# Kernel tuning notes

Measured on AMD Instinct MI355X. Metric: run time of the kernel, lower is better.

## Reference

```python
"""Hybrid bidirectional encoder layer (Hymba-style parallel head groups) applied to two request batches with shared weights.

Inputs:  x_prompt (BATCH, SEQ, D_MODEL), x_sample (DEC_BATCH, DEC_SEQ, D_MODEL), per-layer weights stacked on a leading DEPTH axis.
Outputs: (y_prompt (BATCH, SEQ, D_MODEL), y_sample (DEC_BATCH, DEC_SEQ, D_MODEL)).

Per layer:
  h = RMSNorm(x); one combined input projection -> [q_A | k_A | v_A | q_B | k_B | v_B]
  mixer A: LongNet mixture of dilated sliding-window attentions, (window, dilation) in (128,1),(512,4),(2048,16),
           keys at offsets +-d, +-2d, ... up to window/2 on each side plus self, taken by stride; the three results are
           merged with weights proportional to their softmax denominators. QK-norm, ALiBi on true distance.
  mixer B: banded grouped-query attention, |t-s| <= 128, learned per-head sink logit, QK-norm, ALiBi.
  each mixer output is RMS-normalised, concatenated and passed through one output projection; residual add.
  channel mixer: RMSNorm -> up-projection (gate|value) -> centred depthwise conv (width 3) -> SiLU(gate)*value -> down; residual add.
"""
import jax, jax.numpy as jnp
from jax import lax
import numpy as np

D_MODEL = 1024
BATCH = 1
SEQ = 16384
DEPTH = 1
DEC_BATCH = 16
DEC_SEQ = 2048

HEAD_DIM = 64
N_HEADS_A = 8
N_HEADS_B = 8
N_KV_B = 2
WIDTH_A = N_HEADS_A * HEAD_DIM
WIDTH_B = N_HEADS_B * HEAD_DIM
KV_WIDTH_B = N_KV_B * HEAD_DIM
MIX_WIDTH = WIDTH_A + WIDTH_B
IN_WIDTH = 3 * WIDTH_A + WIDTH_B + 2 * KV_WIDTH_B
DILATED_CONFIGS = ((128, 1), (512, 4), (2048, 16))
WINDOW_B = 128
D_FF = 2816
CONV_WIDTH = 3
EPS = 1e-6
NEG_INF = -1e30


def alibi_slopes():
    n = N_HEADS_A + N_HEADS_B
    h = np.arange(1, n + 1, dtype=np.float32)
    s = np.exp2(-8.0 * h / n).astype(np.float32)
    return jnp.asarray(s[N_HEADS_B:]), jnp.asarray(s[:N_HEADS_B])


def rms_norm(x, g):
    xf = x.astype(jnp.float32)
    y = xf * lax.rsqrt(jnp.mean(xf * xf, axis=-1, keepdims=True) + EPS)
    return (y * g.astype(jnp.float32)).astype(x.dtype)


def banded_attention(q, k, v, key_valid, radius, dist_scale, slopes, sink=None):
    """Bidirectional banded attention with |offset| <= radius, computed in blocks of size radius.
    q: (N, L, G, R, dh); k, v: (N, L, G, dh); key_valid: (N, L) bool; slopes: (G, R);
    dist_scale converts offsets to true token distance for ALiBi; sink: (G, R) or None.
    Returns out (N, L, G, R, dh) float32 and log-denominator lse (N, L, G, R) float32."""
    n, L, G, R, dh = q.shape
    blk = radius
    nb = -(-L // blk)
    pad = nb * blk - L
    q = jnp.pad(q, ((0, 0), (0, pad), (0, 0), (0, 0), (0, 0)))
    kv_pad = ((0, 0), (blk, pad + blk), (0, 0), (0, 0))
    k = jnp.pad(k, kv_pad)
    v = jnp.pad(v, kv_pad)
    valid = jnp.pad(key_valid, ((0, 0), (blk, pad + blk)))

    def windows(a):
        a = a.reshape((n, nb + 2, blk) + a.shape[2:])
        return jnp.concatenate([a[:, :-2], a[:, 1:-1], a[:, 2:]], axis=2)

    kw, vw, mw = windows(k), windows(v), windows(valid)
    qb = q.reshape(n, nb, blk, G, R, dh)
    s = jnp.einsum('nbqgrd,nbkgd->nbgrqk', qb, kw).astype(jnp.float32) * (dh ** -0.5)
    rel = jnp.arange(3 * blk)[None, :] - blk - jnp.arange(blk)[:, None]
    dist = jnp.abs(rel).astype(jnp.float32) * dist_scale
    s = s - slopes.astype(jnp.float32)[:, :, None, None] * dist
    allowed = (jnp.abs(rel) <= radius)[None, None, None, None] & mw[:, :, None, None, None, :]
    s = jnp.where(allowed, s, NEG_INF)
    m = jnp.max(s, axis=-1)
    if sink is not None:
        sk = sink.astype(jnp.float32)[None, None, :, :, None]
        m = jnp.maximum(m, sk)
    p = jnp.exp(s - m[..., None])
    denom = jnp.sum(p, axis=-1)
    if sink is not None:
        denom = denom + jnp.exp(sk - m)
    o = jnp.einsum('nbgrqk,nbkgd->nbqgrd', p.astype(v.dtype), vw).astype(jnp.float32)
    denom_t = jnp.transpose(denom, (0, 1, 4, 2, 3))
    m_t = jnp.transpose(m, (0, 1, 4, 2, 3))
    o = o / denom_t[..., None]
    lse = m_t + jnp.log(denom_t)
    o = o.reshape(n, nb * blk, G, R, dh)[:, :L]
    lse = lse.reshape(n, nb * blk, G, R)[:, :L]
    return o, lse


def dilated_attention(q, k, v, slopes):
    """Mixture of dilated sliding windows. q, k, v: (B, S, H, dh); slopes: (H,). Returns (B, S, H, dh) float32."""
    b, S, H, dh = q.shape
    outs, lses = [], []
    for window, d in DILATED_CONFIGS:
        radius = window // (2 * d)
        Sd = -(-S // d) * d
        pad = ((0, 0), (0, Sd - S), (0, 0), (0, 0))

        def split(a):
            a = a.reshape((b, Sd // d, d) + a.shape[2:])
            a = jnp.swapaxes(a, 1, 2)
            return a.reshape((b * d, Sd // d) + a.shape[3:])

        def merge(a):
            a = a.reshape((b, d, Sd // d) + a.shape[2:])
            a = jnp.swapaxes(a, 1, 2)
            return a.reshape((b, Sd) + a.shape[3:])[:, :S]

        valid = jnp.broadcast_to(jnp.arange(Sd) < S, (b, Sd))
        qs = split(jnp.pad(q, pad))[:, :, :, None]
        ks = split(jnp.pad(k, pad))
        vs = split(jnp.pad(v, pad))
        o, lse = banded_attention(qs, ks, vs, split(valid), radius, float(d), slopes[:, None])
        outs.append(merge(o[:, :, :, 0]))
        lses.append(merge(lse[:, :, :, 0]))
    w = jax.nn.softmax(jnp.stack(lses, axis=0), axis=0)
    return jnp.sum(w[..., None] * jnp.stack(outs, axis=0), axis=0)


def encoder_layer(x, norm1, w_in, q_norm_a, k_norm_a, q_norm_b, k_norm_b, sink_b,
                  out_norm_a, out_norm_b, w_out, norm2, w_up, conv_w, conv_b, w_down):
    b, S, _ = x.shape
    slopes_a, slopes_b = alibi_slopes()
    h = rms_norm(x, norm1)
    proj = h @ w_in
    cuts = [WIDTH_A, 2 * WIDTH_A, 3 * WIDTH_A, 3 * WIDTH_A + WIDTH_B, 3 * WIDTH_A + WIDTH_B + KV_WIDTH_B]
    qa, ka, va, qb, kb, vb = jnp.split(proj, cuts, axis=-1)

    qa = rms_norm(qa.reshape(b, S, N_HEADS_A, HEAD_DIM), q_norm_a)
    ka = rms_norm(ka.reshape(b, S, N_HEADS_A, HEAD_DIM), k_norm_a)
    va = va.reshape(b, S, N_HEADS_A, HEAD_DIM)
    ya = dilated_attention(qa, ka, va, slopes_a).astype(x.dtype).reshape(b, S, WIDTH_A)

    rep = N_HEADS_B // N_KV_B
    qb = rms_norm(qb.reshape(b, S, N_KV_B, rep, HEAD_DIM), q_norm_b)
    kb = rms_norm(kb.reshape(b, S, N_KV_B, HEAD_DIM), k_norm_b)
    vb = vb.reshape(b, S, N_KV_B, HEAD_DIM)
    valid = jnp.ones((b, S), dtype=bool)
    yb, _ = banded_attention(qb, kb, vb, valid, WINDOW_B, 1.0,
                             slopes_b.reshape(N_KV_B, rep), sink_b.reshape(N_KV_B, rep))
    yb = yb.astype(x.dtype).reshape(b, S, WIDTH_B)

    y = jnp.concatenate([rms_norm(ya, out_norm_a), rms_norm(yb, out_norm_b)], axis=-1)
    x = x + y @ w_out

    u = rms_norm(x, norm2) @ w_up
    half = CONV_WIDTH // 2
    up = jnp.pad(u, ((0, 0), (half, half), (0, 0)))
    c = conv_b
    for j in range(CONV_WIDTH):
        c = c + up[:, j:j + S] * conv_w[j]
    gate, val = jnp.split(c, 2, axis=-1)
    return x + (jax.nn.silu(gate) * val) @ w_down


def setup_inputs(seed: int = 0) -> dict:
    key = jax.random.key(seed)
    ks = jax.random.split(key, 20)
    f32 = jnp.float32

    def nrm(k, shape, scale):
        return jax.random.normal(k, shape, f32) * scale

    def gain(k, shape):
        return 1.0 + 0.02 * jax.random.normal(k, shape, f32)

    return {
        'x_prompt': nrm(ks[0], (BATCH, SEQ, D_MODEL), 1.0),
        'x_sample': nrm(ks[1], (DEC_BATCH, DEC_SEQ, D_MODEL), 1.0),
        'norm1': gain(ks[2], (DEPTH, D_MODEL)),
        'w_in': nrm(ks[3], (DEPTH, D_MODEL, IN_WIDTH), D_MODEL ** -0.5),
        'q_norm_a': gain(ks[4], (DEPTH, HEAD_DIM)),
        'k_norm_a': gain(ks[5], (DEPTH, HEAD_DIM)),
        'q_norm_b': gain(ks[6], (DEPTH, HEAD_DIM)),
        'k_norm_b': gain(ks[7], (DEPTH, HEAD_DIM)),
        'sink_b': nrm(ks[8], (DEPTH, N_HEADS_B), 0.1),
        'out_norm_a': gain(ks[9], (DEPTH, WIDTH_A)),
        'out_norm_b': gain(ks[10], (DEPTH, WIDTH_B)),
        'w_out': nrm(ks[11], (DEPTH, MIX_WIDTH, D_MODEL), MIX_WIDTH ** -0.5),
        'norm2': gain(ks[12], (DEPTH, D_MODEL)),
        'w_up': nrm(ks[13], (DEPTH, D_MODEL, 2 * D_FF), D_MODEL ** -0.5),
        'conv_w': nrm(ks[14], (DEPTH, CONV_WIDTH, 2 * D_FF), CONV_WIDTH ** -0.5),
        'conv_b': nrm(ks[15], (DEPTH, 2 * D_FF), 0.02),
        'w_down': nrm(ks[16], (DEPTH, D_FF, D_MODEL), D_FF ** -0.5),
    }


def reference(x_prompt, x_sample, norm1, w_in, q_norm_a, k_norm_a, q_norm_b, k_norm_b, sink_b,
              out_norm_a, out_norm_b, w_out, norm2, w_up, conv_w, conv_b, w_down):
    y_prompt = x_prompt
    y_sample = x_sample
    for l in range(DEPTH):
        layer_args = (norm1[l], w_in[l], q_norm_a[l], k_norm_a[l], q_norm_b[l], k_norm_b[l], sink_b[l],
                      out_norm_a[l], out_norm_b[l], w_out[l], norm2[l], w_up[l], conv_w[l], conv_b[l], w_down[l])
        y_prompt = encoder_layer(y_prompt, *layer_args)
        y_sample = encoder_layer(y_sample, *layer_args)
    return (y_prompt, y_sample)
```

## Files before the change

kernel.hip:

```cpp
#include <hip/hip_runtime.h>
#include <hip/hip_cooperative_groups.h>
#include <cstdio>
#include <cstdint>
namespace cg = cooperative_groups;
namespace pg8 {
#define PG8_LAS __attribute__((address_space(3)))
typedef unsigned short bf16_t;
typedef short bf16x8 __attribute__((ext_vector_type(8)));
typedef float f32x4 __attribute__((ext_vector_type(4)));
typedef unsigned u32x4 __attribute__((ext_vector_type(4)));
constexpr int BM = 256, BK = 64, HALF = 128, HTB = HALF * BK * 2  , STAGE_BYTES = 8 * HTB, NXCD = 8, WGM = 8;

__host__ __device__ __forceinline__ int lds_byte(int r, int c) { const int st = (r >> 4) * 2 + (c >> 5), rr = r & 15, cc = c & 31, ob = rr * 64 + cc * 2; return st * 1024 + (ob ^ (((ob >> 9) & 1) << 5)); }
__host__ __device__ __forceinline__ void stage_rc(int b, int& R, int& C) { const int st = b / 1024, sb = b % 1024, swz = sb ^ (((sb >> 9) & 1) << 5); R = (st >> 1) * 16 + swz / 64; C = (st & 1) * 32 + (swz % 64) / 2; }
__host__ __device__ __forceinline__ int perm32(int rho) { const int n = rho >> 4, i = rho & 15; return 8 * (i >> 2) + 4 * n + (i & 3); }

struct Unit { int pm, pn; };
struct Gemm { const bf16_t* A; const bf16_t* Bt; int M, N, K; int a_tile_rows; };

struct StaticOrder {
    int nM, nN, nwg, G, c;
    __host__ __device__ void init(int M, int N, int G_, int c_) { nM = M / BM; nN = N / BM; nwg = nM * nN; G = G_; c = c_; }
    __host__ __device__ bool next(int i, Unit& u) const {
        const long L = (long)i * G + c; if (L >= nwg) return false;
        int wgid = (int)L; { const int q = nwg / NXCD, r = nwg % NXCD, xcd = wgid % NXCD, off = wgid / NXCD; wgid = (xcd < r ? xcd * (q + 1) : r * (q + 1) + (xcd - r) * q) + off; }
        const int nig = WGM * nN, gid = wgid / nig, fm = gid * WGM, gsz = (nM - fm) < WGM ? (nM - fm) : WGM;
        u.pm = fm + ((wgid % nig) % gsz); u.pn = (wgid % nig) / gsz; return true;
    }
    __device__ __forceinline__ void a_ready(const Unit&) const {}
    __device__ __forceinline__ void done(const Unit&) const {}
};

__device__ __forceinline__ unsigned cvt_pk_bf16(float lo, float hi) { unsigned r; asm volatile("v_cvt_pk_bf16_f32 %0, %1, %2" : "=v"(r) : "v"(lo), "v"(hi)); return r; }
typedef float f32x2 __attribute__((ext_vector_type(2))); typedef __bf16 bf16x2_t __attribute__((ext_vector_type(2)));
__device__ __forceinline__ unsigned cvtpk(float lo, float hi) { f32x2 v = {lo, hi}; bf16x2_t b = __builtin_convertvector(v, bf16x2_t); return __builtin_bit_cast(unsigned, b); }
constexpr int MTOK = 49152, MPROMPT = 16384, DMODEL = 1024, DFF_ = 2816;
__device__ __forceinline__ u32x4 pack8(const f32x4 a, const f32x4 b) { u32x4 w; w.x = cvtpk(a[0], a[1]); w.y = cvtpk(a[2], a[3]); w.z = cvtpk(b[0], b[1]); w.w = cvtpk(b[2], b[3]); return w; }

struct EpiProj {
    static constexpr bool PERM = true, AFTER_DRAIN = false;
    bf16_t* O; int ldc;
    __device__ __forceinline__ void operator()(f32x4 (&acc)[2][2][4][2], const Unit& u, int wr, int wc, int fr, int fq, int wid, int lane) const {
        const int row0 = u.pm * BM + wr * 64 + fr, col0 = u.pn * BM + wc * 32 + 8 * fq;
#pragma unroll
        for (int ai = 0; ai < 2; ++ai)
#pragma unroll
            for (int m = 0; m < 4; ++m) { bf16_t* rowp = O + (size_t)(row0 + ai * HALF + m * 16) * ldc + col0;
#pragma unroll
                for (int bj = 0; bj < 2; ++bj) *(u32x4*)(rowp + bj * HALF) = pack8(acc[ai][bj][m][0], acc[ai][bj][m][1]); }
    }
};
struct EpiOut {
    static constexpr bool PERM = true, AFTER_DRAIN = false;
    const float* xp; const float* xs; bf16_t* xb; float* ssq;
    __device__ __forceinline__ void operator()(f32x4 (&acc)[2][2][4][2], const Unit& u, int wr, int wc, int fr, int fq, int wid, int lane) const {
        const int col0 = u.pn * BM + wc * 32 + 8 * fq;
#pragma unroll
        for (int ai = 0; ai < 2; ++ai)
#pragma unroll
            for (int m = 0; m < 4; ++m) { const int gr = u.pm * BM + ai * HALF + wr * 64 + m * 16 + fr;
                const float* xr = (gr < MPROMPT ? xp + (size_t)gr * DMODEL : xs + (size_t)(gr - MPROMPT) * DMODEL) + col0;
                float s = 0.f;
#pragma unroll
                for (int bj = 0; bj < 2; ++bj) { f32x4 a = *(const f32x4*)(xr + bj * HALF), b = *(const f32x4*)(xr + bj * HALF + 4);
                    a += acc[ai][bj][m][0]; b += acc[ai][bj][m][1];
                    s += (a[0] * a[0] + a[1] * a[1]) + (a[2] * a[2] + a[3] * a[3]) + (b[0] * b[0] + b[1] * b[1]) + (b[2] * b[2] + b[3] * b[3]);
                    *(u32x4*)(xb + (size_t)gr * DMODEL + col0 + bj * HALF) = pack8(a, b); }
                s += __shfl_xor(s, 16); s += __shfl_xor(s, 32);
                if (fq == 0) unsafeAtomicAdd(ssq + gr, s);
                asm volatile("" ::: "memory"); }
    }
};
struct EpiDown {
    static constexpr bool PERM = true, AFTER_DRAIN = false;
    const bf16_t* xb; float* out;
    __device__ __forceinline__ void operator()(f32x4 (&acc)[2][2][4][2], const Unit& u, int wr, int wc, int fr, int fq, int wid, int lane) const {
        const int col0 = u.pn * BM + wc * 32 + 8 * fq;
#pragma unroll
        for (int ai = 0; ai < 2; ++ai)
#pragma unroll
            for (int m = 0; m < 4; ++m) { const int gr = u.pm * BM + ai * HALF + wr * 64 + m * 16 + fr;
                float* o = out + (size_t)gr * DMODEL + col0; const bf16_t* xr = xb + (size_t)gr * DMODEL + col0;
// ... 295 lines not shown
        unsigned* bar = b.bar;
        __builtin_amdgcn_s_waitcnt(0);
        unsigned nloc = b.st[0], nx = b.st[1];
        if (nloc == 0u) { xcd_barrier_complete(bar, b.x, nloc, nx); b.st[0] = nloc; b.st[1] = nx; }
        const unsigned old = xb_add(&bar[XB_XSUB(b.x)], 1u);
        const unsigned gen = old / nloc;
        if (old + 1u == (gen + 1u) * nloc) {
            __builtin_amdgcn_fence(__ATOMIC_RELEASE, "agent");
            asm volatile("s_waitcnt vmcnt(0)" ::: "memory");
            const unsigned og = xb_add(&bar[XB_TOP], 1u);
            const unsigned tg = og / nx;
            if (og + 1u == (tg + 1u) * nx) xb_add(&bar[XB_TOPGEN], 1u);
            else XB_SPIN(xb_ld(&bar[XB_TOPGEN]) == tg, bar);
            __builtin_amdgcn_fence(__ATOMIC_ACQUIRE, "agent");
            xb_add(&bar[XB_XGEN(b.x)], 1u);
            asm volatile("s_waitcnt vmcnt(0)" ::: "memory");
        } else {
            XB_SPIN(xb_ld(&bar[XB_XGEN(b.x)]) == gen, bar);
            __builtin_amdgcn_fence(__ATOMIC_ACQUIRE, "agent");
            asm volatile("s_waitcnt vmcnt(0)" ::: "memory");
        }
    }
    __syncthreads();
}

template <int MAP  >
__device__ __forceinline__ void p0_transpose_item(const float* W, int K, int N, bf16* WT, const float* kgain, LAS float* scr, int item, int lane) {
    const int nblk = N / 32, kb = item / nblk, nb = item % nblk, k0 = 64 * kb, n0 = 32 * nb;
#pragma unroll 8
    for (int i = 0; i < 32; ++i) { const int kk = 2 * i + (lane >> 5); float v = W[(size_t)(k0 + kk) * N + n0 + (lane & 31)]; if (kgain) v *= kgain[k0 + kk]; scr[kk * 33 + (lane & 31)] = v; }
    asm volatile("s_waitcnt lgkmcnt(0)" ::: "memory");
    const int c = lane & 7;
    int r0 = n0;
    if (MAP == 1) r0 = n0 < DFF ? ((n0 >> 7) * 256 + (n0 & 127)) : ((((n0 - DFF) >> 7) * 256) + 128 + ((n0 - DFF) & 127));
#pragma unroll
    for (int j = 0; j < 4; ++j) { const int n = (lane >> 3) + 8 * j; const LAS float* s = scr + (8 * c) * 33 + n;
        v4u o; o.x = cvtpk(s[0 * 33], s[1 * 33]); o.y = cvtpk(s[2 * 33], s[3 * 33]); o.z = cvtpk(s[4 * 33], s[5 * 33]); o.w = cvtpk(s[6 * 33], s[7 * 33]);
        *(v4u*)(WT + (size_t)(r0 + n) * K + k0 + 8 * c) = o; }
    asm volatile("s_waitcnt lgkmcnt(0)" ::: "memory");
}
__device__ __forceinline__ void rms_row_to_bf16(const float* xrow, const float* g, bf16* orow, int lane) {
    const f32x4* xr = (const f32x4*)xrow + lane; const f32x4* gr = (const f32x4*)g + lane;
    f32x4 v[4]; float s = 0.f;
#pragma unroll
    for (int j = 0; j < 4; ++j) { v[j] = xr[64 * j]; s += (v[j].x * v[j].x + v[j].y * v[j].y) + (v[j].z * v[j].z + v[j].w * v[j].w); }
    const float rstd = __builtin_amdgcn_rsqf(wave_sum(s) * (1.f / DM) + EPS);
    unsigned long long* o8 = (unsigned long long*)orow + lane;
#pragma unroll
    for (int j = 0; j < 4; ++j) { const f32x4 gg = gr[64 * j]; o8[64 * j] = (unsigned long long)cvtpk(v[j].x * rstd * gg.x, v[j].y * rstd * gg.y) | ((unsigned long long)cvtpk(v[j].z * rstd * gg.z, v[j].w * rstd * gg.w) << 32); }
}

__device__ __forceinline__ void rms_rows4_to_bf16(const float* xrow, const float* g, bf16* orow, int lane) {
    f32x4 v[4][4]; float s[4];
#pragma unroll
    for (int k = 0; k < 4; ++k)
#pragma unroll
        for (int j = 0; j < 4; ++j) v[k][j] = ((const f32x4*)(xrow + (size_t)k * DM) + lane)[64 * j];
    f32x4 gg[4];
#pragma unroll
    for (int j = 0; j < 4; ++j) gg[j] = ((const f32x4*)g + lane)[64 * j];
#pragma unroll
    for (int k = 0; k < 4; ++k) { s[k] = 0.f;
#pragma unroll
        for (int j = 0; j < 4; ++j) s[k] += (v[k][j].x * v[k][j].x + v[k][j].y * v[k][j].y) + (v[k][j].z * v[k][j].z + v[k][j].w * v[k][j].w); }
#pragma unroll
    for (int o = 1; o < 64; o <<= 1) {
#pragma unroll
        for (int k = 0; k < 4; ++k) s[k] += __shfl_xor(s[k], o); }
#pragma unroll
    for (int k = 0; k < 4; ++k) { const float rstd = __builtin_amdgcn_rsqf(s[k] * (1.f / DM) + EPS);
        unsigned long long* o8 = (unsigned long long*)(orow + (size_t)k * DM) + lane;
#pragma unroll
        for (int j = 0; j < 4; ++j) o8[64 * j] = (unsigned long long)cvtpk(v[k][j].x * rstd * gg[j].x, v[k][j].y * rstd * gg[j].y) | ((unsigned long long)cvtpk(v[k][j].z * rstd * gg[j].z, v[k][j].w * rstd * gg[j].w) << 32); }
}

template <int NKEYS, int NTHR>
__device__ __forceinline__ void stage_load(v4u (&kr)[NKEYS * 8 / NTHR], v4u (&vr)[NKEYS * 8 / NTHR], const bf16* proj, int kcol, int vcol, int tok0, int dshift, int kidx0, int Ls, int t) {
    constexpr int NIT = NKEYS * 8 / NTHR;
    const int c = t & 7;
#pragma unroll
    for (int it = 0; it < NIT; ++it) { const int rho = (it * NTHR + t) >> 3, kidx = kidx0 + rho; const bool ok = (unsigned)kidx < (unsigned)Ls;
        const bf16* rowp = proj + (size_t)(tok0 + ((ok ? kidx : 0) << dshift)) * INW + 8 * c;
        kr[it] = *(const v4u*)(rowp + kcol); vr[it] = *(const v4u*)(rowp + vcol); }
}
template <int NKEYS, int NTHR>
__device__ __forceinline__ void stage_write(const v4u (&kr)[NKEYS * 8 / NTHR], const v4u (&vr)[NKEYS * 8 / NTHR], LAS unsigned char* Kl, LAS unsigned char* Vl, int kidx0, int Ls, const f32x4 g0, const f32x4 g1, int t) {
    constexpr int NIT = NKEYS * 8 / NTHR;
    const int c = t & 7;
#pragma unroll
    for (int it = 0; it < NIT; ++it) { const int rho = (it * NTHR + t) >> 3; const bool ok = (unsigned)(kidx0 + rho) < (unsigned)Ls;
        float f[8] = {bf_lo(kr[it].x), bf_hi(kr[it].x), bf_lo(kr[it].y), bf_hi(kr[it].y), bf_lo(kr[it].z), bf_hi(kr[it].z), bf_lo(kr[it].w), bf_hi(kr[it].w)};
        float ss = (f[0] * f[0] + f[1] * f[1]) + (f[2] * f[2] + f[3] * f[3]) + (f[4] * f[4] + f[5] * f[5]) + (f[6] * f[6] + f[7] * f[7]);
        ss += __shfl_xor(ss, 1); ss += __shfl_xor(ss, 2); ss += __shfl_xor(ss, 4);
        const float rs = ok ? __builtin_amdgcn_rsqf(ss * (1.f / 64.f) + EPS) : 0.f;
        v4u o; o.x = cvtpk(f[0] * rs * g0.x, f[1] * rs * g0.y); o.y = cvtpk(f[2] * rs * g0.z, f[3] * rs * g0.w); o.z = cvtpk(f[4] * rs * g1.x, f[5] * rs * g1.y); o.w = cvtpk(f[6] * rs * g1.z, f[7] * rs * g1.w);
        *(LAS v4u*)(Kl + rho * 128 + 16 * (c ^ ((rho >> 1) & 7))) = o;
        *(LAS v4u*)(Vl + (c >> 2) * (NKEYS * 64) + rho * 64 + (c & 3) * 16) = ok ? vr[it] : (v4u){0u, 0u, 0u, 0u}; }
}
__device__ __forceinline__ void load_q_raw(v4u (&raw)[4], const bf16* qrow, int lane) {
#pragma unroll
    for (int d0 = 0; d0 < 4; ++d0) raw[d0] = *(const v4u*)(qrow + 16 * d0 + 8 * (lane >> 5));
}
__device__ __forceinline__ void norm_q(bf16x8 (&qf)[4], const v4u (&raw)[4], const float* gq, int lane) {
    const int hi = lane >> 5; float ss = 0.f;
#pragma unroll
    for (int d0 = 0; d0 < 4; ++d0) {
        const float a0 = bf_lo(raw[d0].x), a1 = bf_hi(raw[d0].x), a2 = bf_lo(raw[d0].y), a3 = bf_hi(raw[d0].y), a4 = bf_lo(raw[d0].z), a5 = bf_hi(raw[d0].z), a6 = bf_lo(raw[d0].w), a7 = bf_hi(raw[d0].w);
        ss += (a0 * a0 + a1 * a1) + (a2 * a2 + a3 * a3) + (a4 * a4 + a5 * a5) + (a6 * a6 + a7 * a7); }
    ss += __shfl_xor(ss, 32);
    const float rs = __builtin_amdgcn_rsqf(ss * (1.f / 64.f) + EPS) * (0.125f * LOG2E);
#pragma unroll
    for (int d0 = 0; d0 < 4; ++d0) { const f32x4 g0 = *(const f32x4*)(gq + 16 * d0 + 8 * hi), g1 = *(const f32x4*)(gq + 16 * d0 + 8 * hi + 4);
        v4u o; o.x = cvtpk(bf_lo(raw[d0].x) * rs * g0.x, bf_hi(raw[d0].x) * rs * g0.y); o.y = cvtpk(bf_lo(raw[d0].y) * rs * g0.z, bf_hi(raw[d0].y) * rs * g0.w);
        o.z = cvtpk(bf_lo(raw[d0].z) * rs * g1.x, bf_hi(raw[d0].z) * rs * g1.y); o.w = cvtpk(bf_lo(raw[d0].w) * rs * g1.z, bf_hi(raw[d0].w) * rs * g1.w);
        qf[d0] = __builtin_bit_cast(bf16x8, o); }
}
typedef short v4i16_t __attribute__((ext_vector_type(4)));
__device__ __forceinline__ s16x4 vtr(const LAS unsigned char* p) { return __builtin_bit_cast(s16x4, __builtin_amdgcn_ds_read_tr16_b64_v4i16((LAS v4i16_t*)p)); }
template <int R, bool BAND, bool EDGE>
__device__ __forceinline__ void attn_tile(const bf16x8 (&kf)[4], const LAS unsigned char* vq0, int vhs, int j, int kidx_t0, int Ls, const bf16x8 (&qf)[4], float base, float nslope, float negM, f32x16 (&o)[2], float& l, int hi) {
    f32x16 s = {0.f, 0.f, 0.f, 0.f, 0.f, 0.f, 0.f, 0.f, 0.f, 0.f, 0.f, 0.f, 0.f, 0.f, 0.f, 0.f};
#pragma unroll
    for (int d0 = 0; d0 < 4; ++d0) s = __builtin_amdgcn_mfma_f32_32x32x16_bf16(kf[d0], qf[d0], s, 0, 0, 0);
    if (negM != 0.f) {
#pragma unroll
        for (int r = 0; r < 16; ++r) s[r] += negM; }
    const float basej = base + (float)(32 * j);
    float pr[16];
#pragma unroll
    for (int r = 0; r < 16; ++r) { const float relf = basej + (float)((r & 3) + 8 * (r >> 2));
        float p = __builtin_amdgcn_exp2f(__builtin_fmaf(__builtin_fabsf(relf), nslope, s[r]));
        if (BAND) p = (__builtin_fabsf(relf) <= (float)R) ? p : 0.f;
        if (EDGE) { const int kidx = kidx_t0 + 32 * j + (r & 3) + 8 * (r >> 2) + 4 * hi; p = ((unsigned)kidx < (unsigned)Ls) ? p : 0.f; }
        l += p; pr[r] = p; }
    v4u w0, w1; w0.x = cvtpk(pr[0], pr[1]); w0.y = cvtpk(pr[2], pr[3]); w0.z = cvtpk(pr[4], pr[5]); w0.w = cvtpk(pr[6], pr[7]);
    w1.x = cvtpk(pr[8], pr[9]); w1.y = cvtpk(pr[10], pr[11]); w1.z = cvtpk(pr[12], pr[13]); w1.w = cvtpk(pr[14], pr[15]);
    const bf16x8 pa0 = __builtin_bit_cast(bf16x8, w0), pa1 = __builtin_bit_cast(bf16x8, w1);
    const LAS unsigned char* vq = vq0 + j * 2048;
#pragma unroll
    for (int dh = 0; dh < 2; ++dh)
#pragma unroll
        for (int s2 = 0; s2 < 2; ++s2) { const s16x4 lo = vtr(vq + dh * vhs + s2 * 1024), h4 = vtr(vq + dh * vhs + s2 * 1024 + 512);
            const bf16x8 vf = (bf16x8){lo[0], lo[1], lo[2], lo[3], h4[0], h4[1], h4[2], h4[3]};
            o[dh] = __builtin_amdgcn_mfma_f32_32x32x16_bf16(s2 ? pa1 : pa0, vf, o[dh], 0, 0, 0); }
}
template <int NT, int R, bool EDGE>
__device__ __forceinline__ void attn_task(const LAS unsigned char* Kl, const LAS unsigned char* Vl, int vhs, int row0, int kidx_t0, int Ls, const bf16x8 (&qf)[4], float slope2, float negM, f32x16 (&o)[2], float& l, int lane) {
    const int q = lane & 31, hi = lane >> 5;
    const LAS unsigned char* vp = Vl + row0 * 64 + (4 * hi + ((lane & 15) >> 2)) * 64 + (16 * ((lane >> 4) & 1) + 4 * (lane & 3)) * 2;
    const int sw = (q >> 1) & 7;
    const LAS unsigned char* kp0 = Kl + (row0 + q) * 128 + 16 * ((0 + hi) ^ sw); const LAS unsigned char* kp1 = Kl + (row0 + q) * 128 + 16 * ((2 + hi) ^ sw);
    const LAS unsigned char* kp2 = Kl + (row0 + q) * 128 + 16 * ((4 + hi) ^ sw); const LAS unsigned char* kp3 = Kl + (row0 + q) * 128 + 16 * ((6 + hi) ^ sw);
    float base = (float)(4 * hi - R - q); asm volatile("" : "+v"(base));
    const float nslope = -slope2;
#define LOADK(dst, jj) do { dst[0] = *(const LAS bf16x8*)(kp0 + (jj) * 4096); dst[1] = *(const LAS bf16x8*)(kp1 + (jj) * 4096); dst[2] = *(const LAS bf16x8*)(kp2 + (jj) * 4096); dst[3] = *(const LAS bf16x8*)(kp3 + (jj) * 4096); } while (0)
    bf16x8 kf[4];
    LOADK(kf, 0);
    attn_tile<R, true, EDGE>(kf, vp, vhs, 0, kidx_t0, Ls, qf, base, nslope, negM, o, l, hi);
#pragma unroll 1
    for (int j = 1; j < NT - 1; ++j) {
        LOADK(kf, j);
        attn_tile<R, false, EDGE>(kf, vp, vhs, j, kidx_t0, Ls, qf, base, nslope, negM, o, l, hi);
    }
    LOADK(kf, NT - 1);
    attn_tile<R, true, EDGE>(kf, vp, vhs, NT - 1, kidx_t0, Ls, qf, base, nslope, negM, o, l, hi);
#undef LOADK
}
__device__ __forceinline__ void store_partial(const f32x16 (&o)[2], float l, bf16* OB, float* LB, int tokq0, int dshift, int h, int lane) {
    const int hi = lane >> 5, d = lane & 31;
    l += __shfl_xor(l, 32);
    if (hi == 0) LB[(size_t)(tokq0 + (d << dshift)) * 8 + h] = l;
#pragma unroll
    for (int r = 0; r < 16; ++r) { const int qq = (r & 3) + 8 * (r >> 2) + 4 * hi; bf16* p = OB + (size_t)(tokq0 + (qq << dshift)) * 512 + h * 64 + d;
        p[0] = (bf16)(cvtpk(o[0][r], 0.f) & 0xffffu); p[32] = (bf16)(cvtpk(o[1][r], 0.f) & 0xffffu); }
}
struct AUnit { int tok0, dshift, Ls, cc, h, c; };
__device__ __forceinline__ AUnit decode_a(int su) {
    AUnit a; const int sidx = su / 48, k = su % 48, blk = sidx >> 3; a.h = sidx & 7; a.c = 2 - (k >> 4); a.dshift = 2 * a.c; const int kk = k & 15;
    int seq0, S, bis; if (blk < 8) { seq0 = 0; S = 16384; bis = blk; } else { seq0 = MP + 2048 * (blk - 8); S = 2048; bis = 0; }
    a.Ls = S >> a.dshift; const int cpb = 16 >> a.dshift  , res = kk / cpb; a.cc = bis * cpb + kk % cpb; a.tok0 = seq0 + res; return a;
}
struct BUnit { int seq0, S, lcb, g2; };
__device__ __forceinline__ BUnit decode_b(int u) {
    BUnit b; b.g2 = u / 768; const int cb = u % 768;
    if (cb < 256) { b.seq0 = 0; b.S = 16384; b.lcb = cb; } else { b.seq0 = MP + 2048 * ((cb - 256) >> 5); b.S = 2048; b.lcb = (cb - 256) & 31; } return b;
}

#define LDS_BAR() asm volatile("s_waitcnt lgkmcnt(0)\n\ts_barrier" ::: "memory")
#define xp (args.in[0])
#define xs (args.in[1])
#define norm1 (args.in[2])
#define w_in (args.in[3])
#define qna (args.in[4])
#define kna (args.in[5])
#define qnb (args.in[6])
#define knb (args.in[7])
#define sinkb (args.in[8])
#define ona (args.in[9])
// ... 3 lines not shown
#define w_up (args.in[13])
#define conv_w (args.in[14])
#define conv_b (args.in[15])
#define w_down (args.in[16])
#define out (args.dout)
#define SSQ ((float*)(args.ws + WS_SSQ))
#define WIN ((bf16*)(args.ws + WS_WIN))
#define WOUT ((bf16*)(args.ws + WS_WOUT))
#define WUP ((bf16*)(args.ws + WS_WUP))
#define WDN ((bf16*)(args.ws + WS_WDN))
#define XN ((bf16*)(args.ws + WS_XN) + DM)
#define PROJ ((bf16*)(args.ws + WS_PROJ))
#define Y ((bf16*)(args.ws + WS_PROJ))
#define OA ((bf16*)(args.ws + WS_OA))
#define OB ((bf16*)(args.ws + WS_XN) + DM)
#define HB ((bf16*)(args.ws + WS_H))
#define LA ((float*)(args.ws + WS_LA))
#define LBp ((float*)(args.ws + WS_LA) + 3 * (size_t)M * 8)
struct Args { const float* in[17]; float* dout; unsigned char* ws; };
__global__ void __launch_bounds__(NWAVES * 64, 2) fwd_megakernel(Args args) {
    extern __shared__ __attribute__((aligned(16))) unsigned char lds_raw[];
    cg::grid_group grid = cg::this_grid();
    LAS unsigned char* lds = (LAS unsigned char*)lds_raw;
    const int tid = threadIdx.x, lane = tid & 63, wave = __builtin_amdgcn_readfirstlane(tid >> 6);
    const int G = gridDim.x, bx = blockIdx.x;
    if (tid < 2) ((LAS unsigned*)(lds + MISC_OFF))[tid] = 0u;
    const int gw = bx * NWAVES + wave, NGW = G * NWAVES;

    {
        LAS float* scr = (LAS float*)(lds + wave * 16384);
        constexpr int I_IN = (DM / 64) * (INW / 32), I_OUT = (DM / 64) * (DM / 32), I_UP = (DM / 64) * (UPW / 32), I_DN = (DFF / 64) * (DM / 32);
        for (int it = gw; it < I_IN + I_OUT + I_UP + I_DN; it += NGW) {
            int r = it;
            if (r < I_IN) { p0_transpose_item<0>(w_in, DM, INW, WIN, nullptr, scr, r, lane); continue; } r -= I_IN;
            if (r < I_OUT) { p0_transpose_item<0>(w_out, DM, DM, WOUT, nullptr, scr, r, lane); continue; } r -= I_OUT;
            if (r < I_UP) { p0_transpose_item<1>(w_up, DM, UPW, WUP, norm2, scr, r, lane); continue; } r -= I_UP;
            p0_transpose_item<0>(w_down, DFF, DM, WDN, nullptr, scr, r, lane);
        }
        for (int m = gw * 4; m < M; m += NGW * 4) rms_rows4_to_bf16(m < MP ? xp + (size_t)m * DM : xs + (size_t)(m - MP) * DM, norm1, XN + (size_t)m * DM, lane);
        if (bx == 0) for (int i = tid; i < XCD_BAR_WORDS; i += 512) ((unsigned*)(args.ws + WS_BAR))[i] = 0u;
        for (int i = bx * 512 + tid; i < M; i += G * 512) SSQ[i] = 0.f;
    }
    grid.sync();
    XcdBarrier bar = xcd_barrier_post((unsigned*)(args.ws + WS_BAR), (volatile LAS unsigned*)(lds + MISC_OFF));

    {
        pg8::Gemm g{XN, WIN, M, INW, DM, 256}; pg8::StaticOrder S; S.init(M, INW, G, bx);
        pg8::EpiProj E{PROJ, INW};
        pg8::gemm_phase<pg8::EpiProj, pg8::StaticOrder, PG8_ALIGN, PG8_SP2>(lds, g, S, E);
    }
    xcd_barrier(bar);

    {
        const float gqa = fabsf(qna[lane]), gka = fabsf(kna[lane]);
        const float boundA = __builtin_bit_cast(float, __builtin_amdgcn_readfirstlane(__builtin_bit_cast(int, 8.0f * wave_max(gqa) * wave_max(gka) * LOG2E)));
        const float negMa = boundA > 40.f ? -boundA : 0.f;
        {
            const int half = wave >> 2, w4 = wave & 3, th = tid & 255;
            LAS unsigned char* Kl = lds + half * 65536; LAS unsigned char* Vl = Kl + 32768;
            const f32x4 gk0 = *(const f32x4*)(kna + 8 * (th & 7)), gk1 = *(const f32x4*)(kna + 8 * (th & 7) + 4);
            const int ubase = (G == 256) ? (bx & 7) * 576 + (bx >> 3) : bx, ustep = (G == 256) ? 32 : G, uend = (G == 256) ? (bx & 7) * 576 + 576 : 4608;
            v4u kr[8], vr[8], qraw[4]; AUnit nx = decode_a(2 * ubase + half);
            if (ubase < uend) { stage_load<256, 256>(kr, vr, PROJ, KA_OFF + nx.h * 64, VA_OFF + nx.h * 64, nx.tok0, nx.dshift, 128 * nx.cc - 64, nx.Ls, th);
                load_q_raw(qraw, PROJ + (size_t)(nx.tok0 + ((128 * nx.cc + 32 * w4 + (lane & 31)) << nx.dshift)) * INW + QA_OFF + nx.h * 64, lane); }
            for (int u = ubase; u < uend; u += ustep) {
                const AUnit a = nx;
                LDS_BAR();
                stage_write<256, 256>(kr, vr, Kl, Vl, 128 * a.cc - 64, a.Ls, gk0, gk1, th);
                bf16x8 qf[4]; norm_q(qf, qraw, qna, lane);
                LDS_BAR();
                if (u + ustep < uend) { nx = decode_a(2 * (u + ustep) + half);
                    stage_load<256, 256>(kr, vr, PROJ, KA_OFF + nx.h * 64, VA_OFF + nx.h * 64, nx.tok0, nx.dshift, 128 * nx.cc - 64, nx.Ls, th);
                    load_q_raw(qraw, PROJ + (size_t)(nx.tok0 + ((128 * nx.cc + 32 * w4 + (lane & 31)) << nx.dshift)) * INW + QA_OFF + nx.h * 64, lane); }
                const int iq0 = 128 * a.cc + 32 * w4;
                f32x16 o[2]; float l = 0.f;
#pragma unroll
                for (int r = 0; r < 16; ++r) { o[0][r] = 0.f; o[1][r] = 0.f; }
                const float slope2 = exp2f(-0.5f * (float)(a.h + 9)) * (float)(1 << a.dshift) * LOG2E;
                if (iq0 - 64 < 0 || iq0 + 96 > a.Ls) attn_task<5, 64, true>(Kl, Vl, 256 * 64, 32 * w4, iq0 - 64, a.Ls, qf, slope2, negMa, o, l, lane);
                else attn_task<5, 64, false>(Kl, Vl, 256 * 64, 32 * w4, iq0 - 64, a.Ls, qf, slope2, negMa, o, l, lane);
                store_partial(o, l, OA + (size_t)a.c * M * 512, LA + (size_t)a.c * M * 8, a.tok0 + (iq0 << a.dshift), a.dshift, a.h, lane);
            }
        }
        const float gqb = fabsf(qnb[lane]), gkb = fabsf(knb[lane]);
        const float boundB = __builtin_bit_cast(float, __builtin_amdgcn_readfirstlane(__builtin_bit_cast(int, 8.0f * wave_max(gqb) * wave_max(gkb) * LOG2E)));
        const float negMb = boundB > 40.f ? -boundB : 0.f;
        {
            LAS unsigned char* Kb = lds; LAS unsigned char* Vb = lds + 40960;
            const f32x4 gk0 = *(const f32x4*)(knb + 8 * (tid & 7)), gk1 = *(const f32x4*)(knb + 8 * (tid & 7) + 4);
            const int ubase = (G == 256) ? (bx & 7) * 192 + (bx >> 3) : bx, ustep = (G == 256) ? 32 : G, uend = (G == 256) ? (bx & 7) * 192 + 192 : 1536;
            v4u kr[5], vr[5], qraw[4]; BUnit nx = decode_b(ubase);
            if (ubase < uend) { stage_load<320, 512>(kr, vr, PROJ, KB_OFF + nx.g2 * 64, VB_OFF + nx.g2 * 64, nx.seq0, 0, 64 * nx.lcb - 128, nx.S, tid);
                load_q_raw(qraw, PROJ + (size_t)(nx.seq0 + 64 * nx.lcb + 32 * (wave & 1) + (lane & 31)) * INW + QB_OFF + (4 * nx.g2 + (wave >> 1)) * 64, lane); }
            for (int u = ubase; u < uend; u += ustep) {
                const BUnit b = nx;
                LDS_BAR();
                stage_write<320, 512>(kr, vr, Kb, Vb, 64 * b.lcb - 128, b.S, gk0, gk1, tid);
                bf16x8 qf[4]; norm_q(qf, qraw, qnb, lane);
                LDS_BAR();
                if (u + ustep < uend) { nx = decode_b(u + ustep);
                    stage_load<320, 512>(kr, vr, PROJ, KB_OFF + nx.g2 * 64, VB_OFF + nx.g2 * 64, nx.seq0, 0, 64 * nx.lcb - 128, nx.S, tid);
                    load_q_raw(qraw, PROJ + (size_t)(nx.seq0 + 64 * nx.lcb + 32 * (wave & 1) + (lane & 31)) * INW + QB_OFF + (4 * nx.g2 + (wave >> 1)) * 64, lane); }
                const int hb = 4 * b.g2 + (wave >> 1), iq0 = 64 * b.lcb + 32 * (wave & 1);
                f32x16 o[2]; float l = 0.f;
#pragma unroll
                for (int r = 0; r < 16; ++r) { o[0][r] = 0.f; o[1][r] = 0.f; }
                const float slope2 = exp2f(-0.5f * (float)(hb + 1)) * LOG2E;
                if (iq0 - 128 < 0 || iq0 + 160 > b.S) attn_task<9, 128, true>(Kb, Vb, 320 * 64, 32 * (wave & 1), iq0 - 128, b.S, qf, slope2, negMb, o, l, lane);
                else attn_task<9, 128, false>(Kb, Vb, 320 * 64, 32 * (wave & 1), iq0 - 128, b.S, qf, slope2, negMb, o, l, lane);
                store_partial(o, l, OB, LBp, b.seq0 + iq0, 0, hb, lane);
            }
        }
        xcd_barrier(bar);
        {
            const int hh = lane >> 3;
            const float sinkterm = __builtin_amdgcn_exp2f(sinkb[hh] * LOG2E + negMb);
            const f32x4 ga0 = *(const f32x4*)(ona + 8 * lane), ga1 = *(const f32x4*)(ona + 8 * lane + 4), gb0 = *(const f32x4*)(onb + 8 * lane), gb1 = *(const f32x4*)(onb + 8 * lane + 4);
            for (int m0 = gw * 4; m0 < M; m0 += NGW * 4) {
                v4u wa[4][3], wb[4]; float la[4], lb[4];
#pragma unroll
                for (int k = 0; k < 4; ++k) { const int m = m0 + k; la[k] = 0.f;
#pragma unroll
                    for (int c = 0; c < 3; ++c) { wa[k][c] = *(const v4u*)(OA + ((size_t)c * M + m) * 512 + 8 * lane); la[k] += LA[((size_t)c * M + m) * 8 + hh]; }
                    wb[k] = *(const v4u*)(OB + (size_t)m * 512 + 8 * lane); lb[k] = LBp[(size_t)m * 8 + hh] + sinkterm; }
                float ya[4][8], yb[4][8], sa[4], sb[4];
#pragma unroll
                for (int k = 0; k < 4; ++k) { const float ia = 1.0f / la[k], ib = 1.0f / lb[k];
                    ya[k][0] = (bf_lo(wa[k][0].x) + bf_lo(wa[k][1].x) + bf_lo(wa[k][2].x)) * ia; ya[k][1] = (bf_hi(wa[k][0].x) + bf_hi(wa[k][1].x) + bf_hi(wa[k][2].x)) * ia;
                    ya[k][2] = (bf_lo(wa[k][0].y) + bf_lo(wa[k][1].y) + bf_lo(wa[k][2].y)) * ia; ya[k][3] = (bf_hi(wa[k][0].y) + bf_hi(wa[k][1].y) + bf_hi(wa[k][2].y)) * ia;
                    ya[k][4] = (bf_lo(wa[k][0].z) + bf_lo(wa[k][1].z) + bf_lo(wa[k][2].z)) * ia; ya[k][5] = (bf_hi(wa[k][0].z) + bf_hi(wa[k][1].z) + bf_hi(wa[k][2].z)) * ia;
                    ya[k][6] = (bf_lo(wa[k][0].w) + bf_lo(wa[k][1].w) + bf_lo(wa[k][2].w)) * ia; ya[k][7] = (bf_hi(wa[k][0].w) + bf_hi(wa[k][1].w) + bf_hi(wa[k][2].w)) * ia;
                    yb[k][0] = bf_lo(wb[k].x) * ib; yb[k][1] = bf_hi(wb[k].x) * ib; yb[k][2] = bf_lo(wb[k].y) * ib; yb[k][3] = bf_hi(wb[k].y) * ib;
                    yb[k][4] = bf_lo(wb[k].z) * ib; yb[k][5] = bf_hi(wb[k].z) * ib; yb[k][6] = bf_lo(wb[k].w) * ib; yb[k][7] = bf_hi(wb[k].w) * ib;
                    sa[k] = 0.f; sb[k] = 0.f;
#pragma unroll
                    for (int i = 0; i < 8; ++i) { sa[k] += ya[k][i] * ya[k][i]; sb[k] += yb[k][i] * yb[k][i]; } }
#pragma unroll
                for (int o = 1; o < 64; o <<= 1) {
#pragma unroll
                    for (int k = 0; k < 4; ++k) { sa[k] += __shfl_xor(sa[k], o); sb[k] += __shfl_xor(sb[k], o); } }
#pragma unroll
                for (int k = 0; k < 4; ++k) { const int m = m0 + k;
// ... 55 lines not shown
```

Measured before the change: 1.668 ms.

## Fuse QK RMS-norm into input-projection GEMM epilogue with head-aligned weight layout

The q/k RMS-normalisation, gain and softmax scale are now applied once per token in the input-projection GEMM epilogue. The w_in transpose permutes columns so each wave's output covers a whole 64-wide head. This removes the repeated per-tile normalisation of staged keys and queries inside both attention loops, where overlapping windows renormalised the same keys many times. It also adds a compile-time SAFE specialisation so the negM offset add is dropped when it is zero, and inserts s_nop padding before store_partial. It drops the zeroing of out-of-range keys and values during staging and relies on score masking, which could let garbage values through if that masking is incomplete.

```diff
diff --git a/kernel.hip b/kernel.hip
--- a/kernel.hip
+++ b/kernel.hip
@@ -39,15 +39,40 @@
 
 struct EpiProj {
     static constexpr bool PERM = true, AFTER_DRAIN = false;
-    bf16_t* O; int ldc;
+    bf16_t* O; const float* gqa; const float* gka; const float* gqb; const float* gkb;
     __device__ __forceinline__ void operator()(f32x4 (&acc)[2][2][4][2], const Unit& u, int wr, int wc, int fr, int fq, int wid, int lane) const {
-        const int row0 = u.pm * BM + wr * 64 + fr, col0 = u.pn * BM + wc * 32 + 8 * fq;
-#pragma unroll
-        for (int ai = 0; ai < 2; ++ai)
-#pragma unroll
-            for (int m = 0; m < 4; ++m) { bf16_t* rowp = O + (size_t)(row0 + ai * HALF + m * 16) * ldc + col0;
-#pragma unroll
-                for (int bj = 0; bj < 2; ++bj) *(u32x4*)(rowp + bj * HALF) = pack8(acc[ai][bj][m][0], acc[ai][bj][m][1]); }
+        const int hs = 4 * u.pn + wc;
+        const float* g = nullptr; float sc = 1.f;
+        if (hs < 8) { g = gqa; sc = 0.125f * 1.4426950408889634f; } else if (hs < 16) g = gka; else if (hs >= 24 && hs < 32) { g = gqb; sc = 0.125f * 1.4426950408889634f; } else if (hs >= 32 && hs < 34) g = gkb;
+        const int row0 = u.pm * BM + wr * 64 + fr;
+        bf16_t* obase = O + (size_t)row0 * 2304 + 64 * hs + 8 * fq;
+        if (g) {
+            f32x4 gg[2][2];
+#pragma unroll
+            for (int bj = 0; bj < 2; ++bj)
+#pragma unroll
+                for (int n = 0; n < 2; ++n) gg[bj][n] = *(const f32x4*)(g + 32 * bj + 8 * fq + 4 * n) * sc;
+#pragma unroll
+            for (int ai = 0; ai < 2; ++ai)
+#pragma unroll
+                for (int m = 0; m < 4; ++m) { float ss = 0.f;
+#pragma unroll
+                    for (int bj = 0; bj < 2; ++bj)
+#pragma unroll
+                        for (int n = 0; n < 2; ++n) { const f32x4 a = acc[ai][bj][m][n]; ss += (a[0] * a[0] + a[1] * a[1]) + (a[2] * a[2] + a[3] * a[3]); }
+                    ss += __shfl_xor(ss, 16); ss += __shfl_xor(ss, 32);
+                    const float rs = __builtin_amdgcn_rsqf(ss * (1.0f / 64.0f) + 1e-6f);
+                    bf16_t* rowp = obase + (size_t)(ai * HALF + m * 16) * 2304;
+#pragma unroll
+                    for (int bj = 0; bj < 2; ++bj) *(u32x4*)(rowp + 32 * bj) = pack8(acc[ai][bj][m][0] * rs * gg[bj][0], acc[ai][bj][m][1] * rs * gg[bj][1]); }
+        } else {
+#pragma unroll
+            for (int ai = 0; ai < 2; ++ai)
+#pragma unroll
+                for (int m = 0; m < 4; ++m) { bf16_t* rowp = obase + (size_t)(ai * HALF + m * 16) * 2304;
+#pragma unroll
+                    for (int bj = 0; bj < 2; ++bj) *(u32x4*)(rowp + 32 * bj) = pack8(acc[ai][bj][m][0], acc[ai][bj][m][1]); }
+        }
     }
 };
 struct EpiOut {
@@ -409,6 +434,7 @@
     asm volatile("s_waitcnt lgkmcnt(0)" ::: "memory");
     const int c = lane & 7;
     int r0 = n0;
+    if (MAP == 2) { const int hs = n0 >> 6; r0 = 256 * (hs >> 2) + 128 * ((n0 >> 5) & 1) + 32 * (hs & 3); }
     if (MAP == 1) r0 = n0 < DFF ? ((n0 >> 7) * 256 + (n0 & 127)) : ((((n0 - DFF) >> 7) * 256) + 128 + ((n0 - DFF) & 127));
 #pragma unroll
     for (int j = 0; j < 4; ++j) { const int n = (lane >> 3) + 8 * j; const LAS float* s = scr + (8 * c) * 33 + n;
@@ -461,45 +487,26 @@
         kr[it] = *(const v4u*)(rowp + kcol); vr[it] = *(const v4u*)(rowp + vcol); }
 }
 template <int NKEYS, int NTHR>
-__device__ __forceinline__ void stage_write(const v4u (&kr)[NKEYS * 8 / NTHR], const v4u (&vr)[NKEYS * 8 / NTHR], LAS unsigned char* Kl, LAS unsigned char* Vl, int kidx0, int Ls, const f32x4 g0, const f32x4 g1, int t) {
+__device__ __forceinline__ void stage_write(const v4u (&kr)[NKEYS * 8 / NTHR], const v4u (&vr)[NKEYS * 8 / NTHR], LAS unsigned char* Kl, LAS unsigned char* Vl, int t) {
     constexpr int NIT = NKEYS * 8 / NTHR;
     const int c = t & 7;
 #pragma unroll
-    for (int it = 0; it < NIT; ++it) { const int rho = (it * NTHR + t) >> 3; const bool ok = (unsigned)(kidx0 + rho) < (unsigned)Ls;
-        float f[8] = {bf_lo(kr[it].x), bf_hi(kr[it].x), bf_lo(kr[it].y), bf_hi(kr[it].y), bf_lo(kr[it].z), bf_hi(kr[it].z), bf_lo(kr[it].w), bf_hi(kr[it].w)};
-        float ss = (f[0] * f[0] + f[1] * f[1]) + (f[2] * f[2] + f[3] * f[3]) + (f[4] * f[4] + f[5] * f[5]) + (f[6] * f[6] + f[7] * f[7]);
-        ss += __shfl_xor(ss, 1); ss += __shfl_xor(ss, 2); ss += __shfl_xor(ss, 4);
-        const float rs = ok ? __builtin_amdgcn_rsqf(ss * (1.f / 64.f) + EPS) : 0.f;
-        v4u o; o.x = cvtpk(f[0] * rs * g0.x, f[1] * rs * g0.y); o.y = cvtpk(f[2] * rs * g0.z, f[3] * rs * g0.w); o.z = cvtpk(f[4] * rs * g1.x, f[5] * rs * g1.y); o.w = cvtpk(f[6] * rs * g1.z, f[7] * rs * g1.w);
-        *(LAS v4u*)(Kl + rho * 128 + 16 * (c ^ ((rho >> 1) & 7))) = o;
-        *(LAS v4u*)(Vl + (c >> 2) * (NKEYS * 64) + rho * 64 + (c & 3) * 16) = ok ? vr[it] : (v4u){0u, 0u, 0u, 0u}; }
+    for (int it = 0; it < NIT; ++it) { const int rho = (it * NTHR + t) >> 3;
+        *(LAS v4u*)(Kl + rho * 128 + 16 * (c ^ ((rho >> 1) & 7))) = kr[it];
+        *(LAS v4u*)(Vl + (c >> 2) * (NKEYS * 64) + rho * 64 + (c & 3) * 16) = vr[it]; }
 }
 __device__ __forceinline__ void load_q_raw(v4u (&raw)[4], const bf16* qrow, int lane) {
 #pragma unroll
     for (int d0 = 0; d0 < 4; ++d0) raw[d0] = *(const v4u*)(qrow + 16 * d0 + 8 * (lane >> 5));
-}
-__device__ __forceinline__ void norm_q(bf16x8 (&qf)[4], const v4u (&raw)[4], const float* gq, int lane) {
-    const int hi = lane >> 5; float ss = 0.f;
-#pragma unroll
-    for (int d0 = 0; d0 < 4; ++d0) {
-        const float a0 = bf_lo(raw[d0].x), a1 = bf_hi(raw[d0].x), a2 = bf_lo(raw[d0].y), a3 = bf_hi(raw[d0].y), a4 = bf_lo(raw[d0].z), a5 = bf_hi(raw[d0].z), a6 = bf_lo(raw[d0].w), a7 = bf_hi(raw[d0].w);
-        ss += (a0 * a0 + a1 * a1) + (a2 * a2 + a3 * a3) + (a4 * a4 + a5 * a5) + (a6 * a6 + a7 * a7); }
-    ss += __shfl_xor(ss, 32);
-    const float rs = __builtin_amdgcn_rsqf(ss * (1.f / 64.f) + EPS) * (0.125f * LOG2E);
-#pragma unroll
-    for (int d0 = 0; d0 < 4; ++d0) { const f32x4 g0 = *(const f32x4*)(gq + 16 * d0 + 8 * hi), g1 = *(const f32x4*)(gq + 16 * d0 + 8 * hi + 4);
-        v4u o; o.x = cvtpk(bf_lo(raw[d0].x) * rs * g0.x, bf_hi(raw[d0].x) * rs * g0.y); o.y = cvtpk(bf_lo(raw[d0].y) * rs * g0.z, bf_hi(raw[d0].y) * rs * g0.w);
-        o.z = cvtpk(bf_lo(raw[d0].z) * rs * g1.x, bf_hi(raw[d0].z) * rs * g1.y); o.w = cvtpk(bf_lo(raw[d0].w) * rs * g1.z, bf_hi(raw[d0].w) * rs * g1.w);
-        qf[d0] = __builtin_bit_cast(bf16x8, o); }
 }
 typedef short v4i16_t __attribute__((ext_vector_type(4)));
 __device__ __forceinline__ s16x4 vtr(const LAS unsigned char* p) { return __builtin_bit_cast(s16x4, __builtin_amdgcn_ds_read_tr16_b64_v4i16((LAS v4i16_t*)p)); }
-template <int R, bool BAND, bool EDGE>
+template <int R, bool BAND, bool EDGE, bool SAFE>
 __device__ __forceinline__ void attn_tile(const bf16x8 (&kf)[4], const LAS unsigned char* vq0, int vhs, int j, int kidx_t0, int Ls, const bf16x8 (&qf)[4], float base, float nslope, float negM, f32x16 (&o)[2], float& l, int hi) {
     f32x16 s = {0.f, 0.f, 0.f, 0.f, 0.f, 0.f, 0.f, 0.f, 0.f, 0.f, 0.f, 0.f, 0.f, 0.f, 0.f, 0.f};
 #pragma unroll
     for (int d0 = 0; d0 < 4; ++d0) s = __builtin_amdgcn_mfma_f32_32x32x16_bf16(kf[d0], qf[d0], s, 0, 0, 0);
-    if (negM != 0.f) {
+    if (SAFE) {
 #pragma unroll
         for (int r = 0; r < 16; ++r) s[r] += negM; }
     const float basej = base + (float)(32 * j);
@@ -521,7 +528,7 @@
             const bf16x8 vf = (bf16x8){lo[0], lo[1], lo[2], lo[3], h4[0], h4[1], h4[2], h4[3]};
             o[dh] = __builtin_amdgcn_mfma_f32_32x32x16_bf16(s2 ? pa1 : pa0, vf, o[dh], 0, 0, 0); }
 }
-template <int NT, int R, bool EDGE>
+template <int NT, int R, bool EDGE, bool SAFE>
 __device__ __forceinline__ void attn_task(const LAS unsigned char* Kl, const LAS unsigned char* Vl, int vhs, int row0, int kidx_t0, int Ls, const bf16x8 (&qf)[4], float slope2, float negM, f32x16 (&o)[2], float& l, int lane) {
     const int q = lane & 31, hi = lane >> 5;
     const LAS unsigned char* vp = Vl + row0 * 64 + (4 * hi + ((lane & 15) >> 2)) * 64 + (16 * ((lane >> 4) & 1) + 4 * (lane & 3)) * 2;
@@ -533,14 +540,14 @@
 #define LOADK(dst, jj) do { dst[0] = *(const LAS bf16x8*)(kp0 + (jj) * 4096); dst[1] = *(const LAS bf16x8*)(kp1 + (jj) * 4096); dst[2] = *(const LAS bf16x8*)(kp2 + (jj) * 4096); dst[3] = *(const LAS bf16x8*)(kp3 + (jj) * 4096); } while (0)
     bf16x8 kf[4];
     LOADK(kf, 0);
-    attn_tile<R, true, EDGE>(kf, vp, vhs, 0, kidx_t0, Ls, qf, base, nslope, negM, o, l, hi);
+    attn_tile<R, true, EDGE, SAFE>(kf, vp, vhs, 0, kidx_t0, Ls, qf, base, nslope, negM, o, l, hi);
 #pragma unroll 1
     for (int j = 1; j < NT - 1; ++j) {
         LOADK(kf, j);
-        attn_tile<R, false, EDGE>(kf, vp, vhs, j, kidx_t0, Ls, qf, base, nslope, negM, o, l, hi);
+        attn_tile<R, false, EDGE, SAFE>(kf, vp, vhs, j, kidx_t0, Ls, qf, base, nslope, negM, o, l, hi);
     }
     LOADK(kf, NT - 1);
-    attn_tile<R, true, EDGE>(kf, vp, vhs, NT - 1, kidx_t0, Ls, qf, base, nslope, negM, o, l, hi);
+    attn_tile<R, true, EDGE, SAFE>(kf, vp, vhs, NT - 1, kidx_t0, Ls, qf, base, nslope, negM, o, l, hi);
 #undef LOADK
 }
 __device__ __forceinline__ void store_partial(const f32x16 (&o)[2], float l, bf16* OB, float* LB, int tokq0, int dshift, int h, int lane) {
@@ -610,7 +617,7 @@
         constexpr int I_IN = (DM / 64) * (INW / 32), I_OUT = (DM / 64) * (DM / 32), I_UP = (DM / 64) * (UPW / 32), I_DN = (DFF / 64) * (DM / 32);
         for (int it = gw; it < I_IN + I_OUT + I_UP + I_DN; it += NGW) {
             int r = it;
-            if (r < I_IN) { p0_transpose_item<0>(w_in, DM, INW, WIN, nullptr, scr, r, lane); continue; } r -= I_IN;
+            if (r < I_IN) { p0_transpose_item<2>(w_in, DM, INW, WIN, nullptr, scr, r, lane); continue; } r -= I_IN;
             if (r < I_OUT) { p0_transpose_item<0>(w_out, DM, DM, WOUT, nullptr, scr, r, lane); continue; } r -= I_OUT;
             if (r < I_UP) { p0_transpose_item<1>(w_up, DM, UPW, WUP, norm2, scr, r, lane); continue; } r -= I_UP;
             p0_transpose_item<0>(w_down, DFF, DM, WDN, nullptr, scr, r, lane);
@@ -624,7 +631,7 @@
 
     {
         pg8::Gemm g{XN, WIN, M, INW, DM, 256}; pg8::StaticOrder S; S.init(M, INW, G, bx);
-        pg8::EpiProj E{PROJ, INW};
+        pg8::EpiProj E{PROJ, qna, kna, qnb, knb};
         pg8::gemm_phase<pg8::EpiProj, pg8::StaticOrder, PG8_ALIGN, PG8_SP2>(lds, g, S, E);
     }
     xcd_barrier(bar);
@@ -636,7 +643,6 @@
         {
             const int half = wave >> 2, w4 = wave & 3, th = tid & 255;
             LAS unsigned char* Kl = lds + half * 65536; LAS unsigned char* Vl = Kl + 32768;
-            const f32x4 gk0 = *(const f32x4*)(kna + 8 * (th & 7)), gk1 = *(const f32x4*)(kna + 8 * (th & 7) + 4);
             const int ubase = (G == 256) ? (bx & 7) * 576 + (bx >> 3) : bx, ustep = (G == 256) ? 32 : G, uend = (G == 256) ? (bx & 7) * 576 + 576 : 4608;
             v4u kr[8], vr[8], qraw[4]; AUnit nx = decode_a(2 * ubase + half);
             if (ubase < uend) { stage_load<256, 256>(kr, vr, PROJ, KA_OFF + nx.h * 64, VA_OFF + nx.h * 64, nx.tok0, nx.dshift, 128 * nx.cc - 64, nx.Ls, th);
@@ -644,8 +650,10 @@
             for (int u = ubase; u < uend; u += ustep) {
                 const AUnit a = nx;
                 LDS_BAR();
-                stage_write<256, 256>(kr, vr, Kl, Vl, 128 * a.cc - 64, a.Ls, gk0, gk1, th);
-                bf16x8 qf[4]; norm_q(qf, qraw, qna, lane);
+                stage_write<256, 256>(kr, vr, Kl, Vl, th);
+                bf16x8 qf[4];
+#pragma unroll
+                for (int d0 = 0; d0 < 4; ++d0) qf[d0] = __builtin_bit_cast(bf16x8, qraw[d0]);
                 LDS_BAR();
                 if (u + ustep < uend) { nx = decode_a(2 * (u + ustep) + half);
                     stage_load<256, 256>(kr, vr, PROJ, KA_OFF + nx.h * 64, VA_OFF + nx.h * 64, nx.tok0, nx.dshift, 128 * nx.cc - 64, nx.Ls, th);
@@ -655,8 +663,11 @@
 #pragma unroll
                 for (int r = 0; r < 16; ++r) { o[0][r] = 0.f; o[1][r] = 0.f; }
                 const float slope2 = exp2f(-0.5f * (float)(a.h + 9)) * (float)(1 << a.dshift) * LOG2E;
-                if (iq0 - 64 < 0 || iq0 + 96 > a.Ls) attn_task<5, 64, true>(Kl, Vl, 256 * 64, 32 * w4, iq0 - 64, a.Ls, qf, slope2, negMa, o, l, lane);
-                else attn_task<5, 64, false>(Kl, Vl, 256 * 64, 32 * w4, iq0 - 64, a.Ls, qf, slope2, negMa, o, l, lane);
+                const bool edge = iq0 - 64 < 0 || iq0 + 96 > a.Ls;
+                if (__builtin_expect(negMa != 0.f, 0)) { if (edge) attn_task<5, 64, true, true>(Kl, Vl, 256 * 64, 32 * w4, iq0 - 64, a.Ls, qf, slope2, negMa, o, l, lane); else attn_task<5, 64, false, true>(Kl, Vl, 256 * 64, 32 * w4, iq0 - 64, a.Ls, qf, slope2, negMa, o, l, lane); }
+                else if (edge) attn_task<5, 64, true, false>(Kl, Vl, 256 * 64, 32 * w4, iq0 - 64, a.Ls, qf, slope2, 0.f, o, l, lane);
+                else attn_task<5, 64, false, false>(Kl, Vl, 256 * 64, 32 * w4, iq0 - 64, a.Ls, qf, slope2, 0.f, o, l, lane);
+                asm volatile("s_nop 15\n\ts_nop 7" ::: "memory");
                 store_partial(o, l, OA + (size_t)a.c * M * 512, LA + (size_t)a.c * M * 8, a.tok0 + (iq0 << a.dshift), a.dshift, a.h, lane);
             }
         }
@@ -665,7 +676,6 @@
         const float negMb = boundB > 40.f ? -boundB : 0.f;
         {
             LAS unsigned char* Kb = lds; LAS unsigned char* Vb = lds + 40960;
-            const f32x4 gk0 = *(const f32x4*)(knb + 8 * (tid & 7)), gk1 = *(const f32x4*)(knb + 8 * (tid & 7) + 4);
             const int ubase = (G == 256) ? (bx & 7) * 192 + (bx >> 3) : bx, ustep = (G == 256) ? 32 : G, uend = (G == 256) ? (bx & 7) * 192 + 192 : 1536;
             v4u kr[5], vr[5], qraw[4]; BUnit nx = decode_b(ubase);
             if (ubase < uend) { stage_load<320, 512>(kr, vr, PROJ, KB_OFF + nx.g2 * 64, VB_OFF + nx.g2 * 64, nx.seq0, 0, 64 * nx.lcb - 128, nx.S, tid);
@@ -673,8 +683,10 @@
             for (int u = ubase; u < uend; u += ustep) {
                 const BUnit b = nx;
                 LDS_BAR();
-                stage_write<320, 512>(kr, vr, Kb, Vb, 64 * b.lcb - 128, b.S, gk0, gk1, tid);
-                bf16x8 qf[4]; norm_q(qf, qraw, qnb, lane);
+                stage_write<320, 512>(kr, vr, Kb, Vb, tid);
+                bf16x8 qf[4];
+#pragma unroll
+                for (int d0 = 0; d0 < 4; ++d0) qf[d0] = __builtin_bit_cast(bf16x8, qraw[d0]);
                 LDS_BAR();
                 if (u + ustep < uend) { nx = decode_b(u + ustep);
                     stage_load<320, 512>(kr, vr, PROJ, KB_OFF + nx.g2 * 64, VB_OFF + nx.g2 * 64, nx.seq0, 0, 64 * nx.lcb - 128, nx.S, tid);
@@ -684,8 +696,11 @@
 #pragma unroll
                 for (int r = 0; r < 16; ++r) { o[0][r] = 0.f; o[1][r] = 0.f; }
                 const float slope2 = exp2f(-0.5f * (float)(hb + 1)) * LOG2E;
-                if (iq0 - 128 < 0 || iq0 + 160 > b.S) attn_task<9, 128, true>(Kb, Vb, 320 * 64, 32 * (wave & 1), iq0 - 128, b.S, qf, slope2, negMb, o, l, lane);
-                else attn_task<9, 128, false>(Kb, Vb, 320 * 64, 32 * (wave & 1), iq0 - 128, b.S, qf, slope2, negMb, o, l, lane);
+                const bool edge = iq0 - 128 < 0 || iq0 + 160 > b.S;
+                if (__builtin_expect(negMb != 0.f, 0)) { if (edge) attn_task<9, 128, true, true>(Kb, Vb, 320 * 64, 32 * (wave & 1), iq0 - 128, b.S, qf, slope2, negMb, o, l, lane); else attn_task<9, 128, false, true>(Kb, Vb, 320 * 64, 32 * (wave & 1), iq0 - 128, b.S, qf, slope2, negMb, o, l, lane); }
+                else if (edge) attn_task<9, 128, true, false>(Kb, Vb, 320 * 64, 32 * (wave & 1), iq0 - 128, b.S, qf, slope2, 0.f, o, l, lane);
+                else attn_task<9, 128, false, false>(Kb, Vb, 320 * 64, 32 * (wave & 1), iq0 - 128, b.S, qf, slope2, 0.f, o, l, lane);
+                asm volatile("s_nop 15\n\ts_nop 7" ::: "memory");
                 store_partial(o, l, OB, LBp, b.seq0 + iq0, 0, hb, lane);
             }
         }
```

New measurement: 1.606 ms. 3.7% less time.
